# Kernel tuning notes

Hardware: AMD Instinct MI355X
Metric: run time of the kernel (lower is better)

## Reference

```python
import math
import jax
import jax.numpy as jnp
from jax import lax

D_MODEL = 1024
BATCH = 16
SEQ = 256
DEPTH = 4
DEC_BATCH = 4
DEC_SEQ = 1024
PAST_LEN = 512

GRID_W = 64
N_MIXERS = 3
N_ATTN = len(range(0, DEPTH, N_MIXERS))
N_REC = len(range(1, DEPTH, N_MIXERS))
N_FOUR = len(range(2, DEPTH, N_MIXERS))

ATTN_HEADS = 8
ATTN_DH = D_MODEL // ATTN_HEADS // 2
ATTN_DV = 2 * ATTN_DH
ROPE_THETA = 10000.0
Q_BLOCK = 128

REC_HEADS = 8
REC_DK = D_MODEL // REC_HEADS
REC_DV = D_MODEL // REC_HEADS
REC_CHUNK = 16

FOUR_GROUPS = 4
FOUR_DG = D_MODEL // FOUR_GROUPS

D_FF = ((8 * D_MODEL // 3 + 255) // 256) * 256
N_MOD = 6
EPS = 1e-6


F32 = jnp.float32


def rmsnorm(x, g):
    xf = x.astype(F32)
    y = xf * lax.rsqrt(jnp.mean(xf * xf, axis=-1, keepdims=True) + EPS)
    return (y * g.astype(F32)).astype(x.dtype)


def modulation(cond, w, b):
    m = jax.nn.silu(cond.reshape(-1, D_MODEL)) @ w + b
    return [t[:, None, :] for t in jnp.split(m, N_MOD, axis=-1)]


def adanorm(x, g, shift, scale):
    return rmsnorm(x, g) * (1.0 + scale) + shift


def grid_positions(n_tokens):
    rows = n_tokens // GRID_W
    row = jnp.repeat(jnp.arange(rows), GRID_W)
    col = jnp.tile(jnp.arange(GRID_W), rows)
    return row, col


def rope_axis(x, pos):
    half = x.shape[-1] // 2
    inv = ROPE_THETA ** (-jnp.arange(half, dtype=F32) / half)
    ang = pos.astype(F32)[:, None] * inv
    cos = jnp.cos(ang)[None, :, None, None, :]
    sin = jnp.sin(ang)[None, :, None, None, :]
    x1, x2 = x[..., :half], x[..., half:]
    return jnp.concatenate([x1 * cos - x2 * sin, x2 * cos + x1 * sin], axis=-1)


def rope_2d(x, row, col):
    xf = x.astype(F32)
    n = ATTN_DH // 2
    out = jnp.concatenate([rope_axis(xf[..., :n], row), rope_axis(xf[..., n:], col)], axis=-1)
    return out.astype(x.dtype)


def diff_attn_core(q, k, v, lam):
    bsz, lq = q.shape[0], q.shape[1]
    nb = lq // Q_BLOCK
    qb = q.reshape(bsz, nb, Q_BLOCK, ATTN_HEADS, 2, ATTN_DH).swapaxes(0, 1)
    scale = ATTN_DH ** -0.5
    vf = v.astype(F32)

    def one_block(qi):
        s = jnp.einsum('bqhcd,bkhcd->bhcqk', qi, k).astype(F32) * scale
        p = jax.nn.softmax(s, axis=-1)
        pd = p[:, :, 0] - lam * p[:, :, 1]
        return jnp.einsum('bhqk,bkhe->bqhe', pd, vf)

    o = lax.map(one_block, qb)
    return o.swapaxes(0, 1).reshape(bsz, lq, ATTN_HEADS, ATTN_DV)


def attn_project(h, w_qkv):
    bsz, n = h.shape[0], h.shape[1]
    q, k, v = jnp.split(h @ w_qkv, 3, axis=-1)
    q = q.reshape(bsz, n, ATTN_HEADS, 2, ATTN_DH)
    k = k.reshape(bsz, n, ATTN_HEADS, 2, ATTN_DH)
    v = v.reshape(bsz, n, ATTN_HEADS, ATTN_DV)
    return q, k, v


def attn_output(o, g_subln, lam_init, w_o, dtype):
    bsz, n = o.shape[0], o.shape[1]
    o = rmsnorm(o, g_subln) * (1.0 - lam_init)
    return o.reshape(bsz, n, D_MODEL).astype(dtype) @ w_o


def chunk_gla(q, k, v, lf, s0):
    bsz, n, nh, dk = q.shape
    dv = v.shape[-1]
    c = REC_CHUNK
    nc = n // c
    q = q.reshape(bsz, nc, c, nh, dk)
    k = k.reshape(bsz, nc, c, nh, dk)
    v = v.reshape(bsz, nc, c, nh, dv)
    b = jnp.cumsum(lf.reshape(bsz, nc, c, nh, dk), axis=2)
    mask = jnp.tril(jnp.ones((c, c), dtype=bool))[:, :, None, None]
    diff = b[:, :, :, None] - b[:, :, None, :]
    dec = jnp.where(mask, jnp.exp(jnp.where(mask, diff, 0.0)), 0.0)
    a = jnp.sum(q[:, :, :, None] * k[:, :, None, :] * dec, axis=-1)
    o_intra = jnp.einsum('bntsh,bnshv->bnthv', a, v)
    b_last = b[:, :, -1]
    kv = jnp.einsum('bnshk,bnshv->bnhkv', k * jnp.exp(b_last[:, :, None] - b), v)

    def step(s, inp):
        d, kv_c = inp
        return d[..., None] * s + kv_c, s

    s_fin, s_start = lax.scan(step, s0, (jnp.exp(b_last).swapaxes(0, 1), kv.swapaxes(0, 1)))
    o_inter = jnp.einsum('bnthk,nbhkv->bnthv', q * jnp.exp(b), s_start)
    return (o_intra + o_inter).reshape(bsz, n, nh, dv), s_fin


def hgrn_lower_bounds(lb_logits, layer):
    s = jax.nn.softmax(lb_logits.astype(F32), axis=1)
    lb = jnp.cumsum(s, axis=1) - s[:, :1]
    return lb[:, layer]


def hgrn_project(h, w_in, lb):
    bsz, n = h.shape[0], h.shape[1]
    q, vi, g, zf, zb = jnp.split(h @ w_in, 5, axis=-1)
    q = jax.nn.silu(q.astype(F32)).reshape(bsz, n, REC_HEADS, REC_DK)
    vi = vi.astype(F32).reshape(bsz, n, REC_HEADS, REC_DV)

    def gates(z, lbd):
        f = lbd + (1.0 - lbd) * jax.nn.sigmoid(z.astype(F32))
        return (1.0 - f).reshape(bsz, n, REC_HEADS, REC_DK), jnp.log(f).reshape(bsz, n, REC_HEADS, REC_DK)

    kf, lff = gates(zf, lb[0])
    kb, lfb = gates(zb, lb[1])
    return q, vi, g, kf, lff, kb, lfb


def hgrn_mix(q, vi, kf, lff, kb, lfb, s0f, s0b):
    of, sf = chunk_gla(q, kf, vi, lff, s0f)
    ob, sb = chunk_gla(q[:, ::-1], kb[:, ::-1], vi[:, ::-1], lfb[:, ::-1], s0b)
    return of + ob[:, ::-1], jnp.stack([sf, sb], axis=1)


def hgrn_output(o, g, g_out, w_o, dtype):
    bsz, n = o.shape[0], o.shape[1]
    gate = jax.nn.silu(g.astype(F32)).reshape(bsz, n, REC_HEADS, REC_DV)
    o = rmsnorm(o, g_out) * gate
    return o.reshape(bsz, n, D_MODEL).astype(dtype) @ w_o


def fourier_mix(h, w):
    bsz, n = h.shape[0], h.shape[1]
    hg = h.astype(F32).reshape(bsz, n, FOUR_GROUPS, FOUR_DG)
    f = jnp.fft.fftn(hg, axes=(1, 3), norm='ortho').real
    return f.reshape(bsz, n, D_MODEL).astype(h.dtype) @ w


def swiglu(h, w_in, w_out):
    gt, up = jnp.split(h @ w_in, 2, axis=-1)
    return (jax.nn.silu(gt) * up) @ w_out


def setup_inputs(seed: int = 0) -> dict:
    key = jax.random.key(seed)
    ks = jax.random.split(key, 24)
    nrm = jax.random.normal
    d = D_MODEL
    return {
        'x_prompt': nrm(ks[0], (BATCH, SEQ, d), F32),
        'x_sample': nrm(ks[1], (DEC_BATCH, DEC_SEQ, d), F32),
        'cache_attn_k': nrm(ks[2], (DEC_BATCH, N_ATTN, PAST_LEN, ATTN_HEADS, 2, ATTN_DH), F32),
        'cache_attn_v': nrm(ks[3], (DEC_BATCH, N_ATTN, PAST_LEN, ATTN_HEADS, ATTN_DV), F32),
        'state_hgrn': 0.5 * nrm(ks[4], (DEC_BATCH, N_REC, 2, REC_HEADS, REC_DK, REC_DV), F32),
        'c': nrm(ks[5], (DEC_BATCH, d), F32),
        'c_ctx': nrm(ks[6], (d,), F32),
        'w_ada': nrm(ks[7], (DEPTH, d, N_MOD * d), F32) * d ** -0.5,
        'b_ada': 0.02 * nrm(ks[8], (DEPTH, N_MOD * d), F32),
        'g_norm_mix': 1.0 + 0.02 * nrm(ks[9], (DEPTH, d), F32),
        'g_norm_ffn': 1.0 + 0.02 * nrm(ks[10], (DEPTH, d), F32),
        'w_qkv_attn': nrm(ks[11], (N_ATTN, d, 3 * d), F32) * d ** -0.5,
        'lam_attn': 0.1 * nrm(ks[12], (N_ATTN, 4, ATTN_DH), F32),
        'g_subln_attn': 1.0 + 0.02 * nrm(ks[13], (N_ATTN, ATTN_DV), F32),
        'w_o_attn': nrm(ks[14], (N_ATTN, d, d), F32) * d ** -0.5,
        'w_in_rec': nrm(ks[15], (N_REC, d, 5 * d), F32) * d ** -0.5,
        'lb_logits_rec': 0.5 * nrm(ks[16], (2, DEPTH, REC_HEADS * REC_DK), F32),
        'g_out_rec': 1.0 + 0.02 * nrm(ks[17], (N_REC, REC_DV), F32),
        'w_o_rec': nrm(ks[18], (N_REC, d, d), F32) * d ** -0.5,
        'w_four': nrm(ks[19], (N_FOUR, d, d), F32) * d ** -0.5,
        'w_ffn_in': nrm(ks[20], (DEPTH, d, 2 * D_FF), F32) * d ** -0.5,
        'w_ffn_out': nrm(ks[21], (DEPTH, D_FF, d), F32) * D_FF ** -0.5,
        'g_final': 1.0 + 0.02 * nrm(ks[22], (d,), F32),
    }


def reference(x_prompt, x_sample, cache_attn_k, cache_attn_v, state_hgrn, c, c_ctx,
              w_ada, b_ada, g_norm_mix, g_norm_ffn, w_qkv_attn, lam_attn, g_subln_attn, w_o_attn,
              w_in_rec, lb_logits_rec, g_out_rec, w_o_rec, w_four, w_ffn_in, w_ffn_out, g_final):
    n_lat = x_sample.shape[1]
    row, col = grid_positions(n_lat)
    xp, xs = x_prompt, x_sample
    new_k, new_v, new_s = [], [], []
    for i in range(DEPTH):
        kind, j = i % N_MIXERS, i // N_MIXERS
        mp = modulation(c_ctx, w_ada[i], b_ada[i])
        ms = modulation(c, w_ada[i], b_ada[i])
        hp = adanorm(xp, g_norm_mix[i], mp[0], mp[1])
        hs = adanorm(xs, g_norm_mix[i], ms[0], ms[1])
        if kind == 0:
            lam_init = 0.8 - 0.6 * math.exp(-0.3 * i)
            lp = lam_attn[j].astype(F32)
            lam = jnp.exp(jnp.sum(lp[0] * lp[1])) - jnp.exp(jnp.sum(lp[2] * lp[3])) + lam_init
            qp, kp, vp = attn_project(hp, w_qkv_attn[j])
            op = attn_output(diff_attn_core(qp, kp, vp, lam), g_subln_attn[j], lam_init, w_o_attn[j], xp.dtype)
            new_k.append(kp)
            new_v.append(vp)
            qs, ks_, vs = attn_project(hs, w_qkv_attn[j])
            qs, ks_ = rope_2d(qs, row, col), rope_2d(ks_, row, col)
            k_all = jnp.concatenate([cache_attn_k[:, j].astype(ks_.dtype), ks_], axis=1)
            v_all = jnp.concatenate([cache_attn_v[:, j].astype(vs.dtype), vs], axis=1)
            os_ = attn_output(diff_attn_core(qs, k_all, v_all, lam), g_subln_attn[j], lam_init, w_o_attn[j], xs.dtype)
        elif kind == 1:
            lb = hgrn_lower_bounds(lb_logits_rec, i)
            q, vi, g, kf, lff, kb, lfb = hgrn_project(hp, w_in_rec[j], lb)
            zero = jnp.zeros((xp.shape[0], REC_HEADS, REC_DK, REC_DV), F32)
            o, s_ctx = hgrn_mix(q, vi, kf, lff, kb, lfb, zero, zero)
            op = hgrn_output(o, g, g_out_rec[j], w_o_rec[j], xp.dtype)
            new_s.append(s_ctx.astype(xp.dtype))
            q, vi, g, kf, lff, kb, lfb = hgrn_project(hs, w_in_rec[j], lb)
            st = state_hgrn[:, j].astype(F32)
            o, _ = hgrn_mix(q, vi, kf, lff, kb, lfb, st[:, 0], st[:, 1])
            os_ = hgrn_output(o, g, g_out_rec[j], w_o_rec[j], xs.dtype)
        else:
            op = fourier_mix(hp, w_four[j])
            os_ = fourier_mix(hs, w_four[j])
        xp = xp + mp[2] * op
        xs = xs + ms[2] * os_
        xp = xp + mp[5] * swiglu(adanorm(xp, g_norm_ffn[i], mp[3], mp[4]), w_ffn_in[i], w_ffn_out[i])
        xs = xs + ms[5] * swiglu(adanorm(xs, g_norm_ffn[i], ms[3], ms[4]), w_ffn_in[i], w_ffn_out[i])
    y_prompt = rmsnorm(xp, g_final)
    y_sample = rmsnorm(xs, g_final)
    return (y_prompt, y_sample, jnp.stack(new_k, axis=1), jnp.stack(new_v, axis=1), jnp.stack(new_s, axis=1))
```

## Files before the change

### kernel.hip

```cpp
#include <hip/hip_runtime.h>
#include <cstdio>
#include <cstdint>

#define LAS __attribute__((address_space(3)))
#define GAS __attribute__((address_space(1)))
typedef unsigned short bf16_t;
typedef short bf16x8 __attribute__((ext_vector_type(8)));
typedef short s16x4 __attribute__((ext_vector_type(4)));
typedef float f32x2 __attribute__((ext_vector_type(2)));
typedef float f32x4 __attribute__((ext_vector_type(4)));
typedef float f32x8 __attribute__((ext_vector_type(8)));
typedef float f32x16 __attribute__((ext_vector_type(16)));
typedef unsigned u32x2 __attribute__((ext_vector_type(2)));
typedef unsigned u32x4 __attribute__((ext_vector_type(4)));

constexpr int DM = 1024, MTOK = 8192, NCTX = 4096, DFF = 2816, NKV = 4096 + 4 * 1536;
constexpr float EPS = 1e-6f;
constexpr int NWAVES = 8, NTHREADS = 512;

constexpr size_t al256(size_t x) { return (x + 255) / 256 * 256; }
constexpr size_t WS_CTL = 0, CTL_BYTES = 65536;
constexpr size_t WS_MOD = WS_CTL + CTL_BYTES;
constexpr size_t WS_ROPE = WS_MOD + al256(4 * 5 * 6144 * 4);
constexpr size_t WS_LBV = WS_ROPE + 8192;
// ... 511 lines not shown
                u32x4 w;
#pragma unroll
                for (int n = 0; n < 2; ++n) {
                    const f32x4 g = acc[ai][0][m][n] * rs + sv[0][n], up = acc[ai][1][m][n] * rs + sv[1][n];
                    w[2 * n] = cvt_pk_bf16(silu_f(g[0]) * up[0], silu_f(g[1]) * up[1]); w[2 * n + 1] = cvt_pk_bf16(silu_f(g[2]) * up[2], silu_f(g[3]) * up[3]);
                }
                *(u32x4*)(ACT + (size_t)(u.row0 + rl) * DFF + abase) = w;
            }
    }
};
__device__ __forceinline__ void quad_transpose(f32x4& v, int qi) {
#define QT_X1(x) __int_as_float(__builtin_amdgcn_update_dpp(0, __float_as_int(x), 0xB1, 0xF, 0xF, true))
#define QT_X2(x) __int_as_float(__builtin_amdgcn_update_dpp(0, __float_as_int(x), 0x4E, 0xF, 0xF, true))
    const bool o1 = qi & 1, o2 = qi & 2;
    { const float t0 = o1 ? v[0] : v[1], t1 = o1 ? v[2] : v[3]; const float r0 = QT_X1(t0), r1 = QT_X1(t1);
      if (o1) { v[0] = r0; v[2] = r1; } else { v[1] = r0; v[3] = r1; } }
    { const float t0 = o2 ? v[0] : v[2], t1 = o2 ? v[1] : v[3]; const float r0 = QT_X2(t0), r1 = QT_X2(t1);
      if (o2) { v[0] = r0; v[1] = r1; } else { v[2] = r0; v[3] = r1; } }
#undef QT_X1
#undef QT_X2
}
#define DPP_SHR(x, N) __int_as_float(__builtin_amdgcn_update_dpp(0, __float_as_int(x), 0x110 + (N), 0xF, 0xF, true))
#define DPP_SHL(x, N) __int_as_float(__builtin_amdgcn_update_dpp(0, __float_as_int(x), 0x100 + (N), 0xF, 0xF, true))
struct EpiHgrn {
    bf16_t* GH; bf16_t* QTF; bf16_t* KTF; bf16_t* QTB; bf16_t* KTB; bf16_t* KHTF; bf16_t* KHTB; bf16_t* VT; float* DDF; float* DDB; const float* lbv; const float* ssp; const float* sw; LAS unsigned char* lds;
    static constexpr bool PERM = false;
    template <class Sched> __device__ __forceinline__ void prepare(const Sched& S, LAS unsigned char* l, int tid) const { prep_rstd(l, ssp, S, false, tid); }
    __device__ __forceinline__ void operator()(const AccT& acc, const GUnit& u, int ui, int wr, int wc, int fr, int fq) const {
        const LAS float* R = (const LAS float*)(lds + RSTD_OFF) + ui * 256;
        const int t = u.col0 >> 8;
        const float* swc = sw + cond_of_row(u.row0) * 5120 + u.col0 + wc * 32 + 4 * fq;
        f32x4 sv[2][2];
#pragma unroll
        for (int bj = 0; bj < 2; ++bj)
#pragma unroll
            for (int n = 0; n < 2; ++n) sv[bj][n] = *(const f32x4*)(swc + bj * 128 + n * 16);
        if (t >= 16) {
            const int cbase = (u.col0 - 4096) + wc * 32 + 4 * fq;
#pragma unroll
            for (int ai = 0; ai < 2; ++ai)
#pragma unroll
                for (int m = 0; m < 4; ++m) {
                    const int rl = ai * 128 + wr * 64 + m * 16 + fr; const float rs = R[rl];
#pragma unroll
                    for (int bj = 0; bj < 2; ++bj)
#pragma unroll
                        for (int n = 0; n < 2; ++n) { const f32x4 v = acc[ai][bj][m][n] * rs + sv[bj][n];
                            u32x2 w; w.x = cvt_pk_bf16(silu_f(v[0]), silu_f(v[1])); w.y = cvt_pk_bf16(silu_f(v[2]), silu_f(v[3]));
                            *(u32x2*)(GH + (size_t)(u.row0 + rl) * 1024 + cbase + bj * 128 + n * 16) = w; }
                }
            return;
        }
        const int h = t >> 1, kk = (t & 1) * 64 + wc * 16 + 4 * fq, chg = t * 64 + wc * 16 + 4 * fq;
        const f32x4 lb0 = *(const f32x4*)(lbv + chg), lb1 = *(const f32x4*)(lbv + 1024 + chg);
        const int lane = fq * 16 + fr;
#pragma unroll 1
        for (int am = 0; am < 8; ++am) {
            const int ai = am >> 2, m = am & 3;
            f32x4 aq, av, azf, azb;
            switch (am) {
#define HG_CASE(I) case I: aq = acc[(I) >> 2][0][(I) & 3][0]; av = acc[(I) >> 2][0][(I) & 3][1]; azf = acc[(I) >> 2][1][(I) & 3][0]; azb = acc[(I) >> 2][1][(I) & 3][1]; break;
                HG_CASE(0) HG_CASE(1) HG_CASE(2) HG_CASE(3) HG_CASE(4) HG_CASE(5) HG_CASE(6) default: aq = acc[1][0][3][0]; av = acc[1][0][3][1]; azf = acc[1][1][3][0]; azb = acc[1][1][3][1]; break;
#undef HG_CASE
            }
            const int rl = ai * 128 + wr * 64 + m * 16 + fr; const float rs = R[rl];
            const int tok = u.row0 + rl; const size_t cg = (size_t)((tok >> 4) * 8 + h);
            const f32x4 q4 = aq * rs + sv[0][0], v4 = av * rs + sv[0][1], zf = azf * rs + sv[1][0], zb = azb * rs + sv[1][1];
            f32x4 q, kf, kb, bf, bb;
#pragma unroll
            for (int j = 0; j < 4; ++j) { q[j] = silu_f(q4[j]);
                const float ff = lb0[j] + (1.f - lb0[j]) * sigmoid_f(zf[j]), fb = lb1[j] + (1.f - lb1[j]) * sigmoid_f(zb[j]);
                kf[j] = 1.f - ff; kb[j] = 1.f - fb; bf[j] = __logf(ff); bb[j] = __logf(fb); }
#pragma unroll
            for (int j = 0; j < 4; ++j) {
                float x = bf[j]; x += DPP_SHR(x, 1); x += DPP_SHR(x, 2); x += DPP_SHR(x, 4); x += DPP_SHR(x, 8); bf[j] = x;
                float y = bb[j]; y += DPP_SHL(y, 1); y += DPP_SHL(y, 2); y += DPP_SHL(y, 4); y += DPP_SHL(y, 8); bb[j] = y; }
            f32x4 qtf, ktf, khf, ddf, qtb, ktb, khb, ddb;
#pragma unroll
            for (int j = 0; j < 4; ++j) {
                const float ef = __expf(bf[j]), eif = __expf(-bf[j]), eb = __expf(bb[j]), eib = __expf(-bb[j]);
                ddf[j] = __shfl(ef, lane | 15); ddb[j] = __shfl(eb, lane & ~15);
                qtf[j] = q[j] * ef; ktf[j] = kf[j] * eif; khf[j] = ktf[j] * ddf[j];
                qtb[j] = q[j] * eb; ktb[j] = kb[j] * eib; khb[j] = ktb[j] * ddb[j]; }
            const size_t ro = (size_t)tok * 1024 + h * 128 + kk;
            { u32x2 w; w.x = cvt_pk_bf16(qtf[0], qtf[1]); w.y = cvt_pk_bf16(qtf[2], qtf[3]); *(u32x2*)(QTF + ro) = w; }
            { u32x2 w; w.x = cvt_pk_bf16(ktf[0], ktf[1]); w.y = cvt_pk_bf16(ktf[2], ktf[3]); *(u32x2*)(KTF + ro) = w; }
            { u32x2 w; w.x = cvt_pk_bf16(qtb[0], qtb[1]); w.y = cvt_pk_bf16(qtb[2], qtb[3]); *(u32x2*)(QTB + ro) = w; }
            { u32x2 w; w.x = cvt_pk_bf16(ktb[0], ktb[1]); w.y = cvt_pk_bf16(ktb[2], ktb[3]); *(u32x2*)(KTB + ro) = w; }
            f32x4 vt = v4;
            quad_transpose(khf, fr & 3); quad_transpose(khb, fr & 3); quad_transpose(vt, fr & 3);
            const size_t to = (cg * 128 + kk + (fr & 3)) * 16 + (fr & ~3);
            { u32x2 w; w.x = cvt_pk_bf16(khf[0], khf[1]); w.y = cvt_pk_bf16(khf[2], khf[3]); *(u32x2*)(KHTF + to) = w; }
            { u32x2 w; w.x = cvt_pk_bf16(khb[0], khb[1]); w.y = cvt_pk_bf16(khb[2], khb[3]); *(u32x2*)(KHTB + to) = w; }
            { u32x2 w; w.x = cvt_pk_bf16(vt[0], vt[1]); w.y = cvt_pk_bf16(vt[2], vt[3]); *(u32x2*)(VT + to) = w; }
            if (fr == 15) *(f32x4*)(DDF + cg * 128 + kk) = ddf;
            if (fr == 0) *(f32x4*)(DDB + cg * 128 + kk) = ddb;
        }
    }
};
struct EpiFour1 {
    bf16_t* ZT; const float* ssp; const float* sw; LAS unsigned char* lds;
    static constexpr bool PERM = true;
    template <class Sched> __device__ __forceinline__ void prepare(const Sched& S, LAS unsigned char* l, int tid) const { prep_rstd(l, ssp, S, true, tid); }
    __device__ __forceinline__ void operator()(const AccT& acc, const GUnit& u, int ui, int wr, int wc, int fr, int fq) const {
        const LAS float* R = (const LAS float*)(lds + RSTD_OFF) + ui * 256;
        const int cs = u.row0 >> 10;
        const float* swc = sw + cond_of_row(u.col0) * 2048 + u.row0 + wr * 64 + fr;
#pragma unroll
        for (int bj = 0; bj < 2; ++bj) {
            const int tl = bj * 128 + wc * 32 + 8 * fq, tok = u.col0 + tl;
            const f32x4 rs0 = *(const LAS f32x4*)(R + tl), rs1 = *(const LAS f32x4*)(R + tl + 4);
            int off;
            if (tok < NCTX) off = (tok >> 8) * 512 + cs * 256 + (tok & 255);
            else { const int tt = tok - NCTX; off = 8192 + (tt >> 10) * 2048 + cs * 1024 + (tt & 1023); }
#pragma unroll
            for (int ai = 0; ai < 2; ++ai)
#pragma unroll
                for (int m = 0; m < 4; ++m) {
                    const int nrow = (u.row0 & 1023) + ai * 128 + wr * 64 + m * 16 + fr;
                    const float sh = swc[ai * 128 + m * 16];
                    const f32x4 v0 = acc[ai][bj][m][0] * rs0 + sh, v1 = acc[ai][bj][m][1] * rs1 + sh;
                    u32x4 w; w.x = cvt_pk_bf16(v0[0], v0[1]); w.y = cvt_pk_bf16(v0[2], v0[3]); w.z = cvt_pk_bf16(v1[0], v1[1]); w.w = cvt_pk_bf16(v1[2], v1[3]);
                    *(u32x4*)(ZT + (size_t)nrow * 16384 + off) = w;
                }
        }
    }
};
struct EpiBf16 {
    bf16_t* O; int ldc;
    static constexpr bool PERM = false;
    template <class Sched> __device__ __forceinline__ void prepare(const Sched&, LAS unsigned char*, int) const {}
    __device__ __forceinline__ void operator()(const AccT& acc, const GUnit& u, int ui, int wr, int wc, int fr, int fq) const {
        bf16_t* base = O + (size_t)u.aux;
        const int cbase = u.col0 + wc * 32 + 4 * fq;
#pragma unroll
        for (int ai = 0; ai < 2; ++ai)
#pragma unroll
            for (int m = 0; m < 4; ++m) {
                bf16_t* pr = base + (size_t)(u.row0 + ai * 128 + wr * 64 + m * 16 + fr) * ldc + cbase;
#pragma unroll
                for (int bj = 0; bj < 2; ++bj)
#pragma unroll
                    for (int n = 0; n < 2; ++n) { const f32x4 v = acc[ai][bj][m][n]; u32x2 w; w.x = cvt_pk_bf16(v[0], v[1]); w.y = cvt_pk_bf16(v[2], v[3]); *(u32x2*)(pr + bj * 128 + n * 16) = w; }
            }
    }
};
struct GenSched {
    const char* A; const char* A2; const char* B; int lda, ldb, nM, nN, nwg, G, c, nt, mode;
    __device__ __forceinline__ void init(int mode_, const void* A_, const void* A2_, int lda_, const void* B_, int ldb_, int M, int N, int K, int G_, int c_) {
        mode = mode_; A = (const char*)A_; A2 = (const char*)A2_; B = (const char*)B_; lda = lda_; ldb = ldb_; nM = M / 256; nN = N / 256; nwg = (mode_ == 0 || mode_ == 7 || mode_ == 8) ? nM * nN : mode_ == 1 ? 128 : mode_ == 2 ? 32 : mode_ == 5 ? 512 : 256; G = G_; c = c_; nt = K / 64; }
    __device__ __forceinline__ bool next(int i, GUnit& u) const {
        const int L = i * G + c; if (L >= nwg) return false;
        u.aux = 0;
        if (mode == 0 || mode == 7 || mode == 8) {
            if (mode == 7 && i > 0) return false;
            int half = 0; int wgid = L; if (mode == 8) { if (i > 0) return false; half = L & 1; wgid = 256 + (L >> 1); if (wgid >= nM * nN) return false; } { const int q = nwg / 8, r = nwg % 8, xcd = wgid % 8, off = wgid / 8; wgid = (xcd < r ? xcd * (q + 1) : r * (q + 1) + (xcd - r) * q) + off; }
            const int nig = 8 * nN, gid = wgid / nig, fm = gid * 8, gsz = (nM - fm) < 8 ? (nM - fm) : 8;
            const int pm = fm + ((wgid % nig) % gsz), pn = (wgid % nig) / gsz;
            u.A = A + (size_t)pm * 256 * lda * 2; u.B = B + (size_t)(pn * 256 + half * 128) * ldb * 2; u.nt = nt; u.row0 = pm * 256; u.col0 = pn * 256 + half * 128;
        } else if (mode == 1) {
            if (L < 64) { const int b = L >> 4, pm = (L >> 2) & 3, pn = L & 3;
                u.A = A + (size_t)pm * 256 * 2048 * 2; u.B = B + ((size_t)pn * 256 * 16384 + 8192 + b * 2048) * 2; u.nt = 32; u.row0 = NCTX + b * 1024 + pm * 256; u.col0 = pn * 256; }
            else { const int l = L - 64, b = l >> 2, pn = l & 3;
                u.A = A2; u.B = B + ((size_t)pn * 256 * 16384 + b * 512) * 2; u.nt = 8; u.row0 = b * 256; u.col0 = pn * 256; }
        } else if (mode == 5) {
            int wgid = L; { const int xcd = wgid % 8, off = wgid / 8; wgid = xcd * 64 + off; }
            const int gid = wgid >> 7, r = wgid & 127, pm = gid * 8 + (r & 7), pn = r >> 3;
            u.A = A + (size_t)pm * 256 * lda * 2; u.B = B + (size_t)pn * 256 * ldb * 2; u.nt = nt; u.row0 = pm * 256; u.col0 = pn * 256;
        } else if (mode == 6) {
            const int wgid = (L & 7) * 32 + (L >> 3), pm = wgid >> 3, pn = wgid & 7;
            u.A = A + (size_t)pm * 256 * lda * 2; u.B = B + (size_t)(4096 + pn * 128) * ldb * 2; u.nt = nt; u.row0 = pm * 256; u.col0 = 4096 + pn * 128;
// ... 327 lines not shown
  constexpr int SE = 0, SO = 1;
  SLOAD(SE, 0); asm volatile("s_waitcnt vmcnt(0)" ::: "memory"); SWRITE(0, SE); __syncthreads();
  qkt(pA0, pA1, K_lds, qr, r32, hi, cc); partialSM(pA0, pA1, m_reg, mnA, alA);
  SLOAD(SO, KVBLK); if (2 < NT) SLOAD(SE, 2 * KVBLK);
  SWAIT(); SWRITE(1, SO); __syncthreads();
  for (int j = 1; j + 1 < NT; j += 2) {
    SBAR(); qkt(pB0, pB1, (bf16_t*)((char*)K_lds + SHM_K), qr, r32, hi, cc);
    finishSM(pA0, pA1, alA, l_reg, pa0, pa1, pa2, pa3); SBAR();
    SLOAD(SO, (j + 2) * KVBLK); SBAR();
    pv_d0(o, vb0, pa0, pa1, pa2, pa3); partialSM(pB0, pB1, m_reg, mnB, alB);
    __syncthreads(); SWAIT(); SWRITE(0, SE);
    RESC(alB); __syncthreads();
    SBAR(); qkt(pA0, pA1, K_lds, qr, r32, hi, cc);
    finishSM(pB0, pB1, alB, l_reg, pa0, pa1, pa2, pa3); SBAR();
    if (j + 3 < NT) SLOAD(SE, (j + 3) * KVBLK); SBAR();
    pv_d0(o, vb0 + (int)SHM_V, pa0, pa1, pa2, pa3); partialSM(pA0, pA1, m_reg, mnA, alA);
    __syncthreads(); SWAIT(); SWRITE(1, SO);
    RESC(alA); __syncthreads();
  }
  SBAR(); qkt(pB0, pB1, (bf16_t*)((char*)K_lds + SHM_K), qr, r32, hi, cc);
  finishSM(pA0, pA1, alA, l_reg, pa0, pa1, pa2, pa3); SBAR();
  pv_d0(o, vb0, pa0, pa1, pa2, pa3); partialSM(pB0, pB1, m_reg, mnB, alB);
  __syncthreads(); RESC(alB);
  finishSM(pB0, pB1, alB, l_reg, pa0, pa1, pa2, pa3); SBAR();
  pv_d0(o, vb0 + (int)SHM_V, pa0, pa1, pa2, pa3);
  if (hi == 0) li_l[r32] = l_reg; asm volatile("s_waitcnt lgkmcnt(0)" ::: "memory");
  float rli[16];
#pragma unroll
  for (int r = 0; r < 16; ++r) rli[r] = __builtin_amdgcn_rcpf(li_l[crow(r, hi)]);
  __syncthreads();
  float* xch = (float*)lds + qblk * (32 * 128);
  if (cc == 1) {
#pragma unroll
    for (int r = 0; r < 16; ++r)
#pragma unroll
      for (int d0 = 0; d0 < 4; ++d0) xch[crow(r, hi) * 128 + d0 * 32 + r32] = lam * o[d0][r] * rli[r];
  }
  __syncthreads();
  if (cc == 0) {
    float gs[4];
#pragma unroll
    for (int d0 = 0; d0 < 4; ++d0) gs[d0] = gsub[d0 * 32 + r32] * oscale;
#pragma unroll
    for (int r = 0; r < 16; ++r) {
      float ss = 0.f;
#pragma unroll
      for (int d0 = 0; d0 < 4; ++d0) { const float v = o[d0][r] * rli[r] - xch[crow(r, hi) * 128 + d0 * 32 + r32]; o[d0][r] = v; ss += v * v; }
      ss += __shfl_xor(ss, 1); ss += __shfl_xor(ss, 2); ss += __shfl_xor(ss, 4); ss += __shfl_xor(ss, 8); ss += __shfl_xor(ss, 16);
      const float rs = rsqrtf(ss * (1.f / 128.f) + EPS);
      bf16_t* orow = Ob + (long)(qblk * 32 + crow(r, hi)) * LDQ;
#pragma unroll
      for (int d0 = 0; d0 < 4; ++d0) orow[d0 * 32 + r32] = (bf16_t)(cvtpk(o[d0][r] * rs * gs[d0], 0.f) & 0xffff);
    }
  }
  __syncthreads();
#undef SLOAD
#undef SWRITE
#undef SWAIT
#undef RESC
}
#undef KSWZ
#undef SBAR
constexpr int LDS_NEED = 2 * SHM_V + 2 * SHM_K + 8 * 64 * 4;
}

__device__ __forceinline__ void phase_attn(ArgP a, int j, char* lds, int G, int bid) {
    const bf16_t* Q = (const bf16_t*)(a->ws + WS_Q); const bf16_t* KB = (const bf16_t*)(a->ws + WS_KB); const bf16_t* VB = (const bf16_t*)(a->ws + WS_VB);
    bf16_t* O = (bf16_t*)(a->ws + WS_O);
    const float lam = ((const float*)(a->ws + WS_LAM))[j];
    const float oscale = 1.f - (j == 0 ? a->lam_init0 : a->lam_init1);
    const float* gsub = a->in[I_GSUB] + j * 128;
    for (int u = bid; u < 512; u += G) {
        int qrow, krow, seq, h;
        if (u < 256) { const int b = u >> 6; h = (u >> 3) & 7; const int qb = u & 7; qrow = NCTX + b * 1024 + qb * 128; krow = NCTX + b * 1536; seq = 1536; }
        else { const int v = u - 256, b = v >> 4; h = (v >> 1) & 7; const int qb = v & 1; qrow = b * 256 + qb * 128; krow = b * 256; seq = 256; }
        att::diff_attn_unit(Q + (size_t)qrow * 1024 + h * 128, KB + (size_t)krow * 1024 + h * 128, VB + (size_t)krow * 1024 + h * 128, O + (size_t)qrow * 1024 + h * 128,
                            seq, lds, lam, gsub, oscale);
    }
}

namespace hg {
constexpr int QT_OFF = 0, KT_OFF = 64 * 272, KHT_OFF = 2 * 64 * 272, VT_OFF = KHT_OFF + 128 * 144, DD_OFF = VT_OFF + 128 * 144, LDS_NEED = DD_OFF + 4 * 128 * 4;
__device__ __forceinline__ s16x4 pk4(f32x4 v) { u32x2 w; w.x = cvt_pk_bf16(v[0], v[1]); w.y = cvt_pk_bf16(v[2], v[3]); return __builtin_bit_cast(s16x4, w); }
struct Stage { u32x4 q[2], k[2], kh[2], v[2], d; };
__device__ __forceinline__ void scan_unit(int tok0, int n, int h, int dir, int vbase, int nwv, const bf16_t* __restrict__ QT, const bf16_t* __restrict__ KT, const bf16_t* __restrict__ KHT, const bf16_t* __restrict__ VT,
                                          const float* __restrict__ DD, const float* __restrict__ s0, float* __restrict__ sout, bf16_t* __restrict__ Od, LAS unsigned char* lds) {
    const int tid = tid_opaque(), lane = tid & 63, wv = __builtin_amdgcn_readfirstlane(tid >> 6), l15 = lane & 15, g = lane >> 4;
    const bool act = wv < nwv;
    const int vc = vbase + 16 * wv + l15;
    f32x4 S[8];
#pragma unroll
    for (int i = 0; i < 8; ++i) {
        if (s0 && act) {
#pragma unroll
            for (int r = 0; r < 4; ++r) S[i][r] = s0[(size_t)(16 * i + 4 * g + r) * 128 + vc]; }
        else S[i] = (f32x4){0.f, 0.f, 0.f, 0.f};
    }
    const int nms = n >> 6;
    Stage st;
#define HG_LOAD(msn) do { const int tb_ = tok0 + (msn) * 64; \
        _Pragma("unroll") for (int i_ = 0; i_ < 2; ++i_) { const int p_ = tid + 512 * i_; \
            const size_t so_ = (size_t)(tb_ + (p_ >> 4)) * 1024 + h * 128 + (p_ & 15) * 8; st.q[i_] = *(const u32x4*)(QT + so_); st.k[i_] = *(const u32x4*)(KT + so_); \
            const size_t to_ = ((size_t)(((tb_ >> 4) + (p_ >> 8)) * 8 + h) * 128 + ((p_ & 255) >> 1)) * 16 + (p_ & 1) * 8; st.kh[i_] = *(const u32x4*)(KHT + to_); st.v[i_] = *(const u32x4*)(VT + to_); } \
        if (tid < 128) st.d = *(const u32x4*)(DD + (size_t)(((tb_ >> 4) + (tid >> 5)) * 8 + h) * 128 + (tid & 31) * 4); } while (0)
#define HG_STORE() do { \
        _Pragma("unroll") for (int i_ = 0; i_ < 2; ++i_) { const int p_ = tid + 512 * i_; \
            *(LAS u32x4*)(lds + QT_OFF + (p_ >> 4) * 272 + (p_ & 15) * 16) = st.q[i_]; *(LAS u32x4*)(lds + KT_OFF + (p_ >> 4) * 272 + (p_ & 15) * 16) = st.k[i_]; \
            const int lo_ = ((p_ & 255) >> 1) * 144 + ((p_ >> 8) * 16 + (p_ & 1) * 8) * 2; *(LAS u32x4*)(lds + KHT_OFF + lo_) = st.kh[i_]; *(LAS u32x4*)(lds + VT_OFF + lo_) = st.v[i_]; } \
        if (tid < 128) *(LAS u32x4*)(lds + DD_OFF + ((tid >> 5) * 128 + (tid & 31) * 4) * 4) = st.d; } while (0)
    HG_LOAD(dir ? nms - 1 : 0);
    HG_STORE();
    __syncthreads();
    for (int ms = 0; ms < nms; ++ms) {
        const int msn = dir ? nms - 1 - ms : ms;
        if (ms + 1 < nms) HG_LOAD(dir ? msn - 1 : msn + 1);
        __builtin_amdgcn_sched_barrier(0);
        if (act) {
        s16x4 xb[4];
#pragma unroll
        for (int cp = 0; cp < 4; cp += 2) {
            bf16x8 ka[2][4], qb[2][4];
#pragma unroll
            for (int q = 0; q < 2; ++q)
#pragma unroll
                for (int kk = 0; kk < 4; ++kk) {
                    ka[q][kk] = *(const LAS bf16x8*)(lds + KT_OFF + ((cp + q) * 16 + l15) * 272 + kk * 64 + g * 16);
                    qb[q][kk] = *(const LAS bf16x8*)(lds + QT_OFF + ((cp + q) * 16 + l15) * 272 + kk * 64 + g * 16); }
            __builtin_amdgcn_sched_barrier(0);
            f32x4 X0 = {0.f, 0.f, 0.f, 0.f}, X1 = {0.f, 0.f, 0.f, 0.f};
#pragma unroll
            for (int kk = 0; kk < 4; ++kk) { X0 = __builtin_amdgcn_mfma_f32_16x16x32_bf16(ka[0][kk], qb[0][kk], X0, 0, 0, 0); X1 = __builtin_amdgcn_mfma_f32_16x16x32_bf16(ka[1][kk], qb[1][kk], X1, 0, 0, 0); }
#pragma unroll
            for (int r = 0; r < 4; ++r) if (dir ? (4 * g + r < l15) : (4 * g + r > l15)) { X0[r] = 0.f; X1[r] = 0.f; }
            xb[cp] = pk4(X0); xb[cp + 1] = pk4(X1);
            __builtin_amdgcn_sched_barrier(0);
        }
        f32x4 dvA[8]; s16x4 kaA[8], qaA[8], vbA;
#define HG_OPS(c_, DV, KA, QA, VB) do { VB = *(const LAS s16x4*)(lds + VT_OFF + vc * 144 + ((c_) * 16 + 4 * g) * 2); \
            _Pragma("unroll") for (int i_ = 0; i_ < 8; ++i_) { DV[i_] = *(const LAS f32x4*)(lds + DD_OFF + ((c_) * 128 + 16 * i_ + 4 * g) * 4); \
                KA[i_] = *(const LAS s16x4*)(lds + KHT_OFF + (16 * i_ + l15) * 144 + ((c_) * 16 + 4 * g) * 2); \
                QA[i_] = *(const LAS s16x4*)(lds + QT_OFF + ((c_) * 16 + l15) * 272 + (16 * i_ + 4 * g) * 2); } } while (0)
#define HG_CHUNK(c_, XB, DV, KA, QA, VB) do { \
            f32x4 o0_ = {0.f, 0.f, 0.f, 0.f}, o1_ = {0.f, 0.f, 0.f, 0.f}; s16x4 sb_[8]; \
            _Pragma("unroll") for (int i_ = 0; i_ < 8; ++i_) sb_[i_] = pk4(S[i_]); \
            _Pragma("unroll") for (int i_ = 0; i_ < 8; ++i_) S[i_] = __builtin_amdgcn_mfma_f32_16x16x16bf16_1k(KA[i_], VB, S[i_] * DV[i_], 0, 0, 0); \
            _Pragma("unroll") for (int i_ = 0; i_ < 8; i_ += 2) { o0_ = __builtin_amdgcn_mfma_f32_16x16x16bf16_1k(QA[i_], sb_[i_], o0_, 0, 0, 0); o1_ = __builtin_amdgcn_mfma_f32_16x16x16bf16_1k(QA[i_ + 1], sb_[i_ + 1], o1_, 0, 0, 0); } \
            o0_ = __builtin_amdgcn_mfma_f32_16x16x16bf16_1k(XB, VB, o0_, 0, 0, 0); \
            const f32x4 o_ = o0_ + o1_; \
            _Pragma("unroll") for (int r_ = 0; r_ < 4; ++r_) Od[(size_t)(tok0 + msn * 64 + (c_) * 16 + 4 * g + r_) * 1024 + h * 128 + vc] = (bf16_t)(cvt_pk_bf16(o_[r_], 0.f) & 0xffff); } while (0)
#pragma unroll 1
        for (int cc = 0; cc < 4; ++cc) {
            const int c = dir ? 3 - cc : cc;
            const s16x4 xbc = c == 0 ? xb[0] : c == 1 ? xb[1] : c == 2 ? xb[2] : xb[3];
            HG_OPS(c, dvA, kaA, qaA, vbA); __builtin_amdgcn_sched_barrier(0);
            HG_CHUNK(c, xbc, dvA, kaA, qaA, vbA); __builtin_amdgcn_sched_barrier(0);
        }
#undef HG_OPS
#undef HG_CHUNK
        }
        __syncthreads();
        if (ms + 1 < nms) { HG_STORE(); }
        __syncthreads();
    }
#undef HG_LOAD
#undef HG_STORE
    if (sout && act) {
#pragma unroll
        for (int i = 0; i < 8; ++i)
#pragma unroll
            for (int r = 0; r < 4; ++r) sout[(size_t)(16 * i + 4 * g + r) * 128 + vc] = S[i][r];
    }
}
}

__device__ __forceinline__ void phase_scan(ArgP a, LAS unsigned char* lds, int G, int bid) {
    for (int i = 0;; ++i) {
        const int u = i * G + ((i & 1) ? (G - 1 - bid) : bid);
        if (u >= 384) break;
        int tok0, n, h, dir, vbase = 0, nwv = 8; const float* s0 = nullptr; float* sout = nullptr;
        if (u < 128) { const int b = u >> 5; h = (u >> 2) & 7; dir = (u >> 1) & 1; vbase = (u & 1) * 64; nwv = 4; tok0 = NCTX + b * 1024; n = 1024; s0 = a->in[I_ST] + ((size_t)(b * 2 + dir) * 8 + h) * 16384; }
        else { const int v = u - 128, b = v >> 4; h = (v >> 1) & 7; dir = v & 1; tok0 = b * 256; n = 256; sout = a->out + OUT_NS + ((size_t)(b * 2 + dir) * 8 + h) * 16384; }
        hg::scan_unit(tok0, n, h, dir, vbase, nwv, (const bf16_t*)(a->ws + (dir ? WS_QTB : WS_QTF)), (const bf16_t*)(a->ws + (dir ? WS_KTB : WS_KTF)), (const bf16_t*)(a->ws + (dir ? WS_KHTB : WS_KHTF)),
                      (const bf16_t*)(a->ws + WS_VT), (const float*)(a->ws + (dir ? WS_DDB : WS_DDF)), s0, sout, (bf16_t*)(a->ws + (dir ? WS_OB : WS_OF)), lds);
    }
}

#ifndef PHMASK
#define PHMASK 0xFFFF
#endif
#ifndef REPMASK
#define REPMASK 0
#endif
#ifndef XBAR
#define XBAR 0
#endif
enum PhType { T_PRO = 0, T_NORM, T_QKV, T_ATTN, T_RES, T_FFN, T_HIN, T_SCAN, T_HFIN, T_F1, T_FINAL, T_FOLD };
struct PhDesc { int type, layer, sub; };
constexpr int NPH = 24;
__device__ __forceinline__ PhDesc phase_desc(int p) {
    switch (p) {
        case 0: return {T_PRO, 0, 0};
        case 1: return {T_FOLD, 0, 0};
        case 2: return {T_NORM, 0, 0};
        case 3: return {T_QKV, 0, 0}; case 4: return {T_ATTN, 0, 0}; case 5: return {T_RES, 0, 0}; case 6: return {T_FFN, 0, 0}; case 7: return {T_RES, 0, 2};
        case 8: return {T_HIN, 1, 0}; case 9: return {T_SCAN, 1, 0}; case 10: return {T_HFIN, 1, 0}; case 11: return {T_RES, 1, 1}; case 12: return {T_FFN, 1, 0}; case 13: return {T_RES, 1, 2};
        case 14: return {T_F1, 2, 0}; case 15: return {T_RES, 2, 3}; case 16: return {T_FFN, 2, 0}; case 17: return {T_RES, 2, 2};
        case 18: return {T_QKV, 3, 1}; case 19: return {T_ATTN, 3, 1}; case 20: return {T_RES, 3, 0}; case 21: return {T_FFN, 3, 0}; case 22: return {T_RES, 3, 2};
        default: return {T_FINAL, 0, 0};
    }
}

__global__ void __launch_bounds__(NTHREADS, 2) fwd_megakernel(Args a_unused) {
    extern __shared__ __attribute__((aligned(16))) unsigned char lds_raw[];
    LAS unsigned char* lds = (LAS unsigned char*)lds_raw;
    constexpr int G = 256; const int bid = blockIdx.x;
    ArgP a = (ArgP)__builtin_amdgcn_kernarg_segment_ptr();
    for (int u = threadIdx.x; u < (LDS_BYTES - LDSCTL_OFF) / 4; u += NTHREADS) ((LAS unsigned*)(lds + LDSCTL_OFF))[u] = 0u;
    __syncthreads();
    volatile LAS unsigned* MISC = (volatile LAS unsigned*)(lds + MISC_OFF);
    XcdBarrier bar = xcd_barrier_post((unsigned*)(a->ws + WS_CTL), MISC + 8);

    const int nrun = a->ph_hi < NPH ? a->ph_hi + 1 : NPH;
#if REPMASK
    for (int pj = 2 * a->ph_lo; pj < 2 * nrun; ++pj) {
        const int pi = pj >> 1, rep = pj & 1;
        const int ph = pi < a->ph_hi ? pi : NPH - 1;
        const PhDesc d = phase_desc(ph);
        if (rep && !((REPMASK >> d.type) & 1)) continue;
        if (pj > 2 * a->ph_lo) xcd_barrier(bar);
#else
    for (int pi = a->ph_lo; pi < nrun; ++pi) {
        const int rep = 0;
        const int ph = pi < a->ph_hi ? pi : NPH - 1;
        const PhDesc d = phase_desc(ph);
        if (pi > a->ph_lo) xcd_barrier(bar);
#endif
        for (int xb = 0; xb < XBAR; ++xb) xcd_barrier(bar);
#define PH_TID const int tid = tid_opaque(), lane = tid & 63, wave = __builtin_amdgcn_readfirstlane(tid >> 6), gw = bid * NWAVES + wave, ngw = G * NWAVES; (void)lane; (void)gw; (void)ngw
        asm volatile("" : "+s"(a));
        const int L = d.layer;
        switch (d.type) {
#if (PHMASK >> 0) & 1
        case T_PRO: phase_prologue(a, lds, G, bid);
            if (a->ph_hi < NPH) { PH_TID; for (size_t i = (size_t)bid * NTHREADS + tid; i < 29360128 / 4; i += (size_t)G * NTHREADS) ((f32x4*)a->out)[i] = (f32x4){0.f, 0.f, 0.f, 0.f}; }
            break;
#endif
#if (PHMASK >> 1) & 1
        case T_FOLD: {
            GenSched S; S.init(2, a->ws + WS_WFO, nullptr, 1024, a->ws + WS_TC, 1024, 1024, 256, a->ph_hi > 0 ? 256 : 320, G, bid);
            EpiBf16 E{(bf16_t*)(a->ws + WS_WCS), 1024};
            pg8::gemm_phase(lds, 1024, 1024, S, E);
            PH_TID;
            phase_an(a, bid * NTHREADS + tid, G * NTHREADS);
            phase_sw(a, lds, 0xEF, gw, ngw, tid, lane);
        } break;
#endif
#if (PHMASK >> 2) & 1
        case T_NORM: {
            PH_TID;
            phase_first_norm(a, gw, ngw, lane);
            phase_sw(a, lds, 0x10, gw, ngw, tid, lane);
        } break;
#endif
#if (PHMASK >> 3) & 1
        case T_QKV: {
// ... 91 lines not shown
```

Baseline: 1.377 ms.

## Interleave HGRN q/k records and double-buffer scan chunk operand loads

The HGRN input epilogue now writes forward and backward q-tilde/k-tilde into one interleaved per-token, per-head record instead of four separate arrays. The scan therefore loads one 16-byte vector per record position and splits it into the Q and K LDS tiles. The four-chunk inner loop is fully unrolled with two register sets, so LDS operand loads for the next chunk overlap the MFMAs of the current one. The cost is higher register pressure, and the single QTF workspace region must be large enough for all four streams.

```diff
diff --git a/kernel.hip b/kernel.hip
--- a/kernel.hip
+++ b/kernel.hip
@@ -617,11 +617,9 @@
                 ddf[j] = __shfl(ef, lane | 15); ddb[j] = __shfl(eb, lane & ~15);
                 qtf[j] = q[j] * ef; ktf[j] = kf[j] * eif; khf[j] = ktf[j] * ddf[j];
                 qtb[j] = q[j] * eb; ktb[j] = kb[j] * eib; khb[j] = ktb[j] * ddb[j]; }
-            const size_t ro = (size_t)tok * 1024 + h * 128 + kk;
-            { u32x2 w; w.x = cvt_pk_bf16(qtf[0], qtf[1]); w.y = cvt_pk_bf16(qtf[2], qtf[3]); *(u32x2*)(QTF + ro) = w; }
-            { u32x2 w; w.x = cvt_pk_bf16(ktf[0], ktf[1]); w.y = cvt_pk_bf16(ktf[2], ktf[3]); *(u32x2*)(KTF + ro) = w; }
-            { u32x2 w; w.x = cvt_pk_bf16(qtb[0], qtb[1]); w.y = cvt_pk_bf16(qtb[2], qtb[3]); *(u32x2*)(QTB + ro) = w; }
-            { u32x2 w; w.x = cvt_pk_bf16(ktb[0], ktb[1]); w.y = cvt_pk_bf16(ktb[2], ktb[3]); *(u32x2*)(KTB + ro) = w; }
+            bf16_t* rec = QTF + ((size_t)(tok * 8 + h) * 32 + (kk >> 2)) * 16;
+            { u32x4 w; w.x = cvt_pk_bf16(qtf[0], qtf[1]); w.y = cvt_pk_bf16(qtf[2], qtf[3]); w.z = cvt_pk_bf16(ktf[0], ktf[1]); w.w = cvt_pk_bf16(ktf[2], ktf[3]); *(u32x4*)rec = w; }
+            { u32x4 w; w.x = cvt_pk_bf16(qtb[0], qtb[1]); w.y = cvt_pk_bf16(qtb[2], qtb[3]); w.z = cvt_pk_bf16(ktb[0], ktb[1]); w.w = cvt_pk_bf16(ktb[2], ktb[3]); *(u32x4*)(rec + 8) = w; }
             f32x4 vt = v4;
             quad_transpose(khf, fr & 3); quad_transpose(khb, fr & 3); quad_transpose(vt, fr & 3);
             const size_t to = (cg * 128 + kk + (fr & 3)) * 16 + (fr & ~3);
@@ -1115,8 +1113,8 @@
 namespace hg {
 constexpr int QT_OFF = 0, KT_OFF = 64 * 272, KHT_OFF = 2 * 64 * 272, VT_OFF = KHT_OFF + 128 * 144, DD_OFF = VT_OFF + 128 * 144, LDS_NEED = DD_OFF + 4 * 128 * 4;
 __device__ __forceinline__ s16x4 pk4(f32x4 v) { u32x2 w; w.x = cvt_pk_bf16(v[0], v[1]); w.y = cvt_pk_bf16(v[2], v[3]); return __builtin_bit_cast(s16x4, w); }
-struct Stage { u32x4 q[2], k[2], kh[2], v[2], d; };
-__device__ __forceinline__ void scan_unit(int tok0, int n, int h, int dir, int vbase, int nwv, const bf16_t* __restrict__ QT, const bf16_t* __restrict__ KT, const bf16_t* __restrict__ KHT, const bf16_t* __restrict__ VT,
+struct Stage { u32x4 qk[4], kh[2], v[2], d; };
+__device__ __forceinline__ void scan_unit(int tok0, int n, int h, int dir, int vbase, int nwv, const bf16_t* __restrict__ QK, const bf16_t* __restrict__ KHT, const bf16_t* __restrict__ VT,
                                           const float* __restrict__ DD, const float* __restrict__ s0, float* __restrict__ sout, bf16_t* __restrict__ Od, LAS unsigned char* lds) {
     const int tid = tid_opaque(), lane = tid & 63, wv = __builtin_amdgcn_readfirstlane(tid >> 6), l15 = lane & 15, g = lane >> 4;
     const bool act = wv < nwv;
@@ -1132,14 +1130,16 @@
     const int nms = n >> 6;
     Stage st;
 #define HG_LOAD(msn) do { const int tb_ = tok0 + (msn) * 64; \
+        _Pragma("unroll") for (int i_ = 0; i_ < 4; ++i_) { const int p_ = tid + 512 * i_; \
+            st.qk[i_] = *(const u32x4*)(QK + ((size_t)((tb_ + (p_ >> 5)) * 8 + h) * 32 + (p_ & 31)) * 16 + dir * 8); } \
         _Pragma("unroll") for (int i_ = 0; i_ < 2; ++i_) { const int p_ = tid + 512 * i_; \
-            const size_t so_ = (size_t)(tb_ + (p_ >> 4)) * 1024 + h * 128 + (p_ & 15) * 8; st.q[i_] = *(const u32x4*)(QT + so_); st.k[i_] = *(const u32x4*)(KT + so_); \
             const size_t to_ = ((size_t)(((tb_ >> 4) + (p_ >> 8)) * 8 + h) * 128 + ((p_ & 255) >> 1)) * 16 + (p_ & 1) * 8; st.kh[i_] = *(const u32x4*)(KHT + to_); st.v[i_] = *(const u32x4*)(VT + to_); } \
         if (tid < 128) st.d = *(const u32x4*)(DD + (size_t)(((tb_ >> 4) + (tid >> 5)) * 8 + h) * 128 + (tid & 31) * 4); } while (0)
 #define HG_STORE() do { \
+        _Pragma("unroll") for (int i_ = 0; i_ < 4; ++i_) { const int p_ = tid + 512 * i_; u32x2 lo_, hi_; lo_.x = st.qk[i_].x; lo_.y = st.qk[i_].y; hi_.x = st.qk[i_].z; hi_.y = st.qk[i_].w; \
+            *(LAS u32x2*)(lds + QT_OFF + (p_ >> 5) * 272 + (p_ & 31) * 8) = lo_; *(LAS u32x2*)(lds + KT_OFF + (p_ >> 5) * 272 + (p_ & 31) * 8) = hi_; } \
         _Pragma("unroll") for (int i_ = 0; i_ < 2; ++i_) { const int p_ = tid + 512 * i_; \
-            *(LAS u32x4*)(lds + QT_OFF + (p_ >> 4) * 272 + (p_ & 15) * 16) = st.q[i_]; *(LAS u32x4*)(lds + KT_OFF + (p_ >> 4) * 272 + (p_ & 15) * 16) = st.k[i_]; \
-            const int lo_ = ((p_ & 255) >> 1) * 144 + ((p_ >> 8) * 16 + (p_ & 1) * 8) * 2; *(LAS u32x4*)(lds + KHT_OFF + lo_) = st.kh[i_]; *(LAS u32x4*)(lds + VT_OFF + lo_) = st.v[i_]; } \
+            const int lo2_ = ((p_ & 255) >> 1) * 144 + ((p_ >> 8) * 16 + (p_ & 1) * 8) * 2; *(LAS u32x4*)(lds + KHT_OFF + lo2_) = st.kh[i_]; *(LAS u32x4*)(lds + VT_OFF + lo2_) = st.v[i_]; } \
         if (tid < 128) *(LAS u32x4*)(lds + DD_OFF + ((tid >> 5) * 128 + (tid & 31) * 4) * 4) = st.d; } while (0)
     HG_LOAD(dir ? nms - 1 : 0);
     HG_STORE();
@@ -1168,26 +1168,27 @@
             xb[cp] = pk4(X0); xb[cp + 1] = pk4(X1);
             __builtin_amdgcn_sched_barrier(0);
         }
-        f32x4 dvA[8]; s16x4 kaA[8], qaA[8], vbA;
-#define HG_OPS(c_, DV, KA, QA, VB) do { VB = *(const LAS s16x4*)(lds + VT_OFF + vc * 144 + ((c_) * 16 + 4 * g) * 2); \
+        f32x4 dvA[8], dvB[8]; s16x4 kaA[8], kaB[8], vbA, vbB;
+#define HG_OPS(c_, DV, KA, VB) do { VB = *(const LAS s16x4*)(lds + VT_OFF + vc * 144 + ((c_) * 16 + 4 * g) * 2); \
             _Pragma("unroll") for (int i_ = 0; i_ < 8; ++i_) { DV[i_] = *(const LAS f32x4*)(lds + DD_OFF + ((c_) * 128 + 16 * i_ + 4 * g) * 4); \
-                KA[i_] = *(const LAS s16x4*)(lds + KHT_OFF + (16 * i_ + l15) * 144 + ((c_) * 16 + 4 * g) * 2); \
-                QA[i_] = *(const LAS s16x4*)(lds + QT_OFF + ((c_) * 16 + l15) * 272 + (16 * i_ + 4 * g) * 2); } } while (0)
-#define HG_CHUNK(c_, XB, DV, KA, QA, VB) do { \
-            f32x4 o0_ = {0.f, 0.f, 0.f, 0.f}, o1_ = {0.f, 0.f, 0.f, 0.f}; s16x4 sb_[8]; \
-            _Pragma("unroll") for (int i_ = 0; i_ < 8; ++i_) sb_[i_] = pk4(S[i_]); \
+                KA[i_] = *(const LAS s16x4*)(lds + KHT_OFF + (16 * i_ + l15) * 144 + ((c_) * 16 + 4 * g) * 2); } } while (0)
+#define HG_CHUNK(c_, XB, DV, KA, VB) do { \
+            f32x4 o0_ = {0.f, 0.f, 0.f, 0.f}, o1_ = {0.f, 0.f, 0.f, 0.f}; s16x4 sb_[8], qa_[8]; \
+            _Pragma("unroll") for (int i_ = 0; i_ < 8; ++i_) { sb_[i_] = pk4(S[i_]); qa_[i_] = *(const LAS s16x4*)(lds + QT_OFF + ((c_) * 16 + l15) * 272 + (16 * i_ + 4 * g) * 2); } \
             _Pragma("unroll") for (int i_ = 0; i_ < 8; ++i_) S[i_] = __builtin_amdgcn_mfma_f32_16x16x16bf16_1k(KA[i_], VB, S[i_] * DV[i_], 0, 0, 0); \
-            _Pragma("unroll") for (int i_ = 0; i_ < 8; i_ += 2) { o0_ = __builtin_amdgcn_mfma_f32_16x16x16bf16_1k(QA[i_], sb_[i_], o0_, 0, 0, 0); o1_ = __builtin_amdgcn_mfma_f32_16x16x16bf16_1k(QA[i_ + 1], sb_[i_ + 1], o1_, 0, 0, 0); } \
+            _Pragma("unroll") for (int i_ = 0; i_ < 8; i_ += 2) { o0_ = __builtin_amdgcn_mfma_f32_16x16x16bf16_1k(qa_[i_], sb_[i_], o0_, 0, 0, 0); o1_ = __builtin_amdgcn_mfma_f32_16x16x16bf16_1k(qa_[i_ + 1], sb_[i_ + 1], o1_, 0, 0, 0); } \
             o0_ = __builtin_amdgcn_mfma_f32_16x16x16bf16_1k(XB, VB, o0_, 0, 0, 0); \
             const f32x4 o_ = o0_ + o1_; \
             _Pragma("unroll") for (int r_ = 0; r_ < 4; ++r_) Od[(size_t)(tok0 + msn * 64 + (c_) * 16 + 4 * g + r_) * 1024 + h * 128 + vc] = (bf16_t)(cvt_pk_bf16(o_[r_], 0.f) & 0xffff); } while (0)
-#pragma unroll 1
-        for (int cc = 0; cc < 4; ++cc) {
-            const int c = dir ? 3 - cc : cc;
-            const s16x4 xbc = c == 0 ? xb[0] : c == 1 ? xb[1] : c == 2 ? xb[2] : xb[3];
-            HG_OPS(c, dvA, kaA, qaA, vbA); __builtin_amdgcn_sched_barrier(0);
-            HG_CHUNK(c, xbc, dvA, kaA, qaA, vbA); __builtin_amdgcn_sched_barrier(0);
-        }
+        const int c0 = dir ? 3 : 0, cs = dir ? -1 : 1;
+        HG_OPS(c0, dvA, kaA, vbA); __builtin_amdgcn_sched_barrier(0);
+        HG_OPS(c0 + cs, dvB, kaB, vbB); __builtin_amdgcn_sched_barrier(0);
+        { const s16x4 x0 = dir ? xb[3] : xb[0]; HG_CHUNK(c0, x0, dvA, kaA, vbA); } __builtin_amdgcn_sched_barrier(0);
+        HG_OPS(c0 + 2 * cs, dvA, kaA, vbA); __builtin_amdgcn_sched_barrier(0);
+        { const s16x4 x1 = dir ? xb[2] : xb[1]; HG_CHUNK(c0 + cs, x1, dvB, kaB, vbB); } __builtin_amdgcn_sched_barrier(0);
+        HG_OPS(c0 + 3 * cs, dvB, kaB, vbB); __builtin_amdgcn_sched_barrier(0);
+        { const s16x4 x2 = dir ? xb[1] : xb[2]; HG_CHUNK(c0 + 2 * cs, x2, dvA, kaA, vbA); } __builtin_amdgcn_sched_barrier(0);
+        { const s16x4 x3 = dir ? xb[0] : xb[3]; HG_CHUNK(c0 + 3 * cs, x3, dvB, kaB, vbB); }
 #undef HG_OPS
 #undef HG_CHUNK
         }
@@ -1213,7 +1214,7 @@
         int tok0, n, h, dir, vbase = 0, nwv = 8; const float* s0 = nullptr; float* sout = nullptr;
         if (u < 128) { const int b = u >> 5; h = (u >> 2) & 7; dir = (u >> 1) & 1; vbase = (u & 1) * 64; nwv = 4; tok0 = NCTX + b * 1024; n = 1024; s0 = a->in[I_ST] + ((size_t)(b * 2 + dir) * 8 + h) * 16384; }
         else { const int v = u - 128, b = v >> 4; h = (v >> 1) & 7; dir = v & 1; tok0 = b * 256; n = 256; sout = a->out + OUT_NS + ((size_t)(b * 2 + dir) * 8 + h) * 16384; }
-        hg::scan_unit(tok0, n, h, dir, vbase, nwv, (const bf16_t*)(a->ws + (dir ? WS_QTB : WS_QTF)), (const bf16_t*)(a->ws + (dir ? WS_KTB : WS_KTF)), (const bf16_t*)(a->ws + (dir ? WS_KHTB : WS_KHTF)),
+        hg::scan_unit(tok0, n, h, dir, vbase, nwv, (const bf16_t*)(a->ws + WS_QTF), (const bf16_t*)(a->ws + (dir ? WS_KHTB : WS_KHTF)),
                       (const bf16_t*)(a->ws + WS_VT), (const float*)(a->ws + (dir ? WS_DDB : WS_DDF)), s0, sout, (bf16_t*)(a->ws + (dir ? WS_OB : WS_OF)), lds);
     }
 }
```

After: 1.376 ms. No clear change (-0.1%).
